# Kernel optimization log

Measured on AMD Instinct MI355X. Metric: run time of the kernel, lower is better.

The kernel has to match this reference:

```python
"""Hybrid autoregressive decoder trunk: 2 interleaved layers (S5 diagonal SSM, then MoBA block-sparse attention).

Each layer: h += 1/2 * SwiGLU(RMSNorm(h)); h += Mixer_i(RMSNorm(h)); h += 1/2 * SwiGLU(RMSNorm(h)).
Layer i uses token mixer (i mod 2): 0 -> S5 diagonal state-space layer, 1 -> MoBA attention.
Input x: (BATCH, SEQ, D_MODEL) float32. Output: (BATCH, SEQ, D_MODEL).
"""
import math
import jax, jax.numpy as jnp
from jax import lax

D_MODEL = 1024
BATCH = 1
SEQ = 16384
DEPTH = 2

N_MIXERS = 2
N_A = (DEPTH + 1) // N_MIXERS
N_B = DEPTH // N_MIXERS

S5_WIDTH = D_MODEL
S5_GROUP = 16
S5_GROUPS = S5_WIDTH // S5_GROUP
S5_STATE = 64
S5_CHUNK = 128
S5_DT_MIN = 1e-3
S5_DT_MAX = 1e-1

N_HEADS = 8
HEAD_DIM = D_MODEL // N_HEADS
ATTN_WIDTH = N_HEADS * HEAD_DIM
MOBA_BLOCK = 256
MOBA_TOPK = 3
Q_BLOCK = 128
ROPE_THETA = 500000.0
ROT_DIM = HEAD_DIM // 4

D_FF = 2816
MACARON_WEIGHT = 0.5
EPS = 1e-6


def rms_norm(x, g):
    xf = x.astype(jnp.float32)
    y = xf * lax.rsqrt(jnp.mean(xf * xf, axis=-1, keepdims=True) + EPS)
    return (y * g.astype(jnp.float32)).astype(x.dtype)


def swiglu(h, w_gate, w_up, w_down):
    return (jax.nn.silu(h @ w_gate) * (h @ w_up)) @ w_down


def cmul(ar, ai, br, bi):
    return ar * br - ai * bi, ar * bi + ai * br


def s5_mixer(h, w_in, a_re, a_im, log_dt, b_re, b_im, c_re, c_im, d_skip, w_glu, w_out):
    f32 = jnp.float32
    bsz, seq, _ = h.shape
    u = (h @ w_in).astype(f32)
    dt = jnp.exp(log_dt.astype(f32))[:, None]
    a_re = a_re.astype(f32)
    a_im = a_im.astype(f32)
    mag = jnp.exp(a_re * dt)
    lam_re = mag * jnp.cos(a_im * dt)
    lam_im = mag * jnp.sin(a_im * dt)
    den = a_re * a_re + a_im * a_im
    num_re = lam_re - 1.0
    coef_re = (num_re * a_re + lam_im * a_im) / den
    coef_im = (lam_im * a_re - num_re * a_im) / den
    bb_re, bb_im = cmul(coef_re[..., None], coef_im[..., None], b_re.astype(f32), b_im.astype(f32))
    c_re = c_re.astype(f32)
    c_im = c_im.astype(f32)
    n_chunks = seq // S5_CHUNK
    u_chunks = u.reshape(bsz, n_chunks, S5_CHUNK, S5_GROUPS, S5_GROUP).transpose(1, 0, 2, 3, 4)
    lam_re_b = jnp.broadcast_to(lam_re, (bsz, S5_CHUNK, S5_GROUPS, S5_STATE))
    lam_im_b = jnp.broadcast_to(lam_im, (bsz, S5_CHUNK, S5_GROUPS, S5_STATE))

    def combine(left, right):
        a1r, a1i, b1r, b1i = left
        a2r, a2i, b2r, b2i = right
        ar, ai = cmul(a2r, a2i, a1r, a1i)
        br, bi = cmul(a2r, a2i, b1r, b1i)
        return ar, ai, br + b2r, bi + b2i

    def step(carry, u_c):
        h_re0, h_im0 = carry
        bu_re = jnp.einsum('bcgn,gpn->bcgp', u_c, bb_re)
        bu_im = jnp.einsum('bcgn,gpn->bcgp', u_c, bb_im)
        pr, pi, sr, si = lax.associative_scan(combine, (lam_re_b, lam_im_b, bu_re, bu_im), axis=1)
        cr, ci = cmul(pr, pi, h_re0[:, None], h_im0[:, None])
        st_re = sr + cr
        st_im = si + ci
        y = jnp.einsum('bcgp,gnp->bcgn', st_re, c_re) - jnp.einsum('bcgp,gnp->bcgn', st_im, c_im)
        return (st_re[:, -1], st_im[:, -1]), y

    init = (jnp.zeros((bsz, S5_GROUPS, S5_STATE), f32), jnp.zeros((bsz, S5_GROUPS, S5_STATE), f32))
    _, ys = lax.scan(step, init, u_chunks)
    y = ys.transpose(1, 0, 2, 3, 4).reshape(bsz, seq, S5_WIDTH) + d_skip.astype(f32) * u
    g = jax.nn.gelu(y)
    g = g * jax.nn.sigmoid(g @ w_glu.astype(f32))
    return g.astype(h.dtype) @ w_out


def partial_rope(x, cos, sin):
    half = ROT_DIM // 2
    x1 = x[..., :half]
    x2 = x[..., half:ROT_DIM]
    c = cos[None, :, None, :]
    s = sin[None, :, None, :]
    return jnp.concatenate([x1 * c - x2 * s, x2 * c + x1 * s, x[..., ROT_DIM:]], axis=-1)


def moba_mixer(h, w_qkv, q_gain, k_gain, w_out):
    f32 = jnp.float32
    bsz, seq, _ = h.shape
    qkv = (h @ w_qkv).reshape(bsz, seq, 3, N_HEADS, HEAD_DIM)
    q = rms_norm(qkv[:, :, 0], q_gain).astype(f32)
    k = rms_norm(qkv[:, :, 1], k_gain).astype(f32)
    v = qkv[:, :, 2].astype(f32)
    pos = jnp.arange(seq, dtype=f32)
    inv_freq = ROPE_THETA ** (-jnp.arange(0, ROT_DIM, 2, dtype=f32) / ROT_DIM)
    ang = pos[:, None] * inv_freq[None, :]
    cos, sin = jnp.cos(ang), jnp.sin(ang)
    q = partial_rope(q, cos, sin) * (HEAD_DIM ** -0.5)
    k = partial_rope(k, cos, sin)
    n_blocks = -(-seq // MOBA_BLOCK)
    pad = n_blocks * MOBA_BLOCK - seq
    k_pad = jnp.pad(k, ((0, 0), (0, pad), (0, 0), (0, 0)))
    v_pad = jnp.pad(v, ((0, 0), (0, pad), (0, 0), (0, 0)))
    k_blk = k_pad.reshape(bsz, n_blocks, MOBA_BLOCK, N_HEADS, HEAD_DIM)
    v_blk = v_pad.reshape(bsz, n_blocks, MOBA_BLOCK, N_HEADS, HEAD_DIM)
    k_mean = k_blk.mean(axis=2)
    k_bh = k_blk.transpose(0, 3, 1, 2, 4)
    v_bh = v_blk.transpose(0, 3, 1, 2, 4)
    top_k = min(MOBA_TOPK, n_blocks)
    b_idx = jnp.arange(bsz)[:, None, None]
    h_idx = jnp.arange(N_HEADS)[None, None, :]
    blk_ids = jnp.arange(n_blocks)

    def attend_chunk(c):
        start = c * Q_BLOCK
        q_c = lax.dynamic_slice_in_dim(q, start, Q_BLOCK, axis=1)
        q_pos = start + jnp.arange(Q_BLOCK)
        own = start // MOBA_BLOCK
        gate = jnp.einsum('bqhd,bnhd->bqhn', q_c, k_mean)
        gate = jnp.where(blk_ids < own, gate, -jnp.inf)
        _, sel = lax.top_k(gate, top_k)
        k_own = lax.dynamic_slice_in_dim(k_pad, own * MOBA_BLOCK, MOBA_BLOCK, axis=1)
        v_own = lax.dynamic_slice_in_dim(v_pad, own * MOBA_BLOCK, MOBA_BLOCK, axis=1)
        k_pos = own * MOBA_BLOCK + jnp.arange(MOBA_BLOCK)
        s_own = jnp.einsum('bqhd,bkhd->bqhk', q_c, k_own)
        causal = (k_pos[None, :] <= q_pos[:, None])[None, :, None, :]
        s_own = jnp.where(causal, s_own, -jnp.inf)
        scores = []
        for j in range(top_k):
            k_sel = k_bh[b_idx, h_idx, sel[..., j]]
            s_j = jnp.einsum('bqhd,bqhkd->bqhk', q_c, k_sel)
            scores.append(jnp.where(j < own, s_j, -jnp.inf))
        scores.append(s_own)
        p = jax.nn.softmax(jnp.concatenate(scores, axis=-1), axis=-1)
        p_parts = jnp.split(p, top_k + 1, axis=-1)
        out = jnp.einsum('bqhk,bkhd->bqhd', p_parts[-1], v_own)
        for j in range(top_k):
            v_sel = v_bh[b_idx, h_idx, sel[..., j]]
            out = out + jnp.einsum('bqhk,bqhkd->bqhd', p_parts[j], v_sel)
        return out

    outs = lax.map(attend_chunk, jnp.arange(seq // Q_BLOCK))
    o = outs.transpose(1, 0, 2, 3, 4).reshape(bsz, seq, ATTN_WIDTH).astype(h.dtype)
    return o @ w_out


def setup_inputs(seed: int = 0) -> dict:
    key = jax.random.key(seed)
    ks = jax.random.split(key, 24)
    f32 = jnp.float32
    nrm = lambda k, shape, scale: jax.random.normal(k, shape, f32) * scale
    x = nrm(ks[0], (BATCH, SEQ, D_MODEL), 1.0)
    ffn_norm = 1.0 + nrm(ks[1], (DEPTH, 2, D_MODEL), 0.02)
    ffn_w_gate = nrm(ks[2], (DEPTH, 2, D_MODEL, D_FF), D_MODEL ** -0.5)
    ffn_w_up = nrm(ks[3], (DEPTH, 2, D_MODEL, D_FF), D_MODEL ** -0.5)
    ffn_w_down = nrm(ks[4], (DEPTH, 2, D_FF, D_MODEL), D_FF ** -0.5)
    mix_norm = 1.0 + nrm(ks[5], (DEPTH, D_MODEL), 0.02)
    s5_w_in = nrm(ks[6], (N_A, D_MODEL, S5_WIDTH), D_MODEL ** -0.5)
    s5_a_re = -0.5 + nrm(ks[7], (N_A, S5_GROUPS, S5_STATE), 0.01)
    s5_a_im = math.pi * jnp.arange(S5_STATE, dtype=f32)[None, None, :] + nrm(ks[8], (N_A, S5_GROUPS, S5_STATE), 0.01)
    s5_log_dt = jax.random.uniform(ks[9], (N_A, S5_GROUPS), f32, math.log(S5_DT_MIN), math.log(S5_DT_MAX))
    s5_b_re = nrm(ks[10], (N_A, S5_GROUPS, S5_STATE, S5_GROUP), (2 * S5_GROUP) ** -0.5)
    s5_b_im = nrm(ks[11], (N_A, S5_GROUPS, S5_STATE, S5_GROUP), (2 * S5_GROUP) ** -0.5)
    s5_c_re = nrm(ks[12], (N_A, S5_GROUPS, S5_GROUP, S5_STATE), S5_STATE ** -0.5)
    s5_c_im = nrm(ks[13], (N_A, S5_GROUPS, S5_GROUP, S5_STATE), S5_STATE ** -0.5)
    s5_d = nrm(ks[14], (N_A, S5_WIDTH), 1.0)
    s5_w_glu = nrm(ks[15], (N_A, S5_WIDTH, S5_WIDTH), S5_WIDTH ** -0.5)
    s5_w_out = nrm(ks[16], (N_A, S5_WIDTH, D_MODEL), S5_WIDTH ** -0.5)
    moba_w_qkv = nrm(ks[17], (N_B, D_MODEL, 3 * ATTN_WIDTH), D_MODEL ** -0.5)
    moba_q_norm = 1.0 + nrm(ks[18], (N_B, HEAD_DIM), 0.02)
    moba_k_norm = 1.0 + nrm(ks[19], (N_B, HEAD_DIM), 0.02)
    moba_w_out = nrm(ks[20], (N_B, ATTN_WIDTH, D_MODEL), ATTN_WIDTH ** -0.5)
    return {'x': x, 'ffn_norm': ffn_norm, 'ffn_w_gate': ffn_w_gate, 'ffn_w_up': ffn_w_up,
            'ffn_w_down': ffn_w_down, 'mix_norm': mix_norm, 's5_w_in': s5_w_in,
            's5_a_re': s5_a_re, 's5_a_im': s5_a_im, 's5_log_dt': s5_log_dt,
            's5_b_re': s5_b_re, 's5_b_im': s5_b_im, 's5_c_re': s5_c_re, 's5_c_im': s5_c_im,
            's5_d': s5_d, 's5_w_glu': s5_w_glu, 's5_w_out': s5_w_out,
            'moba_w_qkv': moba_w_qkv, 'moba_q_norm': moba_q_norm, 'moba_k_norm': moba_k_norm,
            'moba_w_out': moba_w_out}


def reference(x, ffn_norm, ffn_w_gate, ffn_w_up, ffn_w_down, mix_norm, s5_w_in,
              s5_a_re, s5_a_im, s5_log_dt, s5_b_re, s5_b_im, s5_c_re, s5_c_im,
              s5_d, s5_w_glu, s5_w_out, moba_w_qkv, moba_q_norm, moba_k_norm, moba_w_out):
    h = x
    for layer in range(DEPTH):
        h = h + MACARON_WEIGHT * swiglu(rms_norm(h, ffn_norm[layer, 0]), ffn_w_gate[layer, 0],
                                        ffn_w_up[layer, 0], ffn_w_down[layer, 0])
        hn = rms_norm(h, mix_norm[layer])
        i = layer // N_MIXERS
        if layer % N_MIXERS == 0:
            h = h + s5_mixer(hn, s5_w_in[i], s5_a_re[i], s5_a_im[i], s5_log_dt[i], s5_b_re[i],
                             s5_b_im[i], s5_c_re[i], s5_c_im[i], s5_d[i], s5_w_glu[i], s5_w_out[i])
        else:
            h = h + moba_mixer(hn, moba_w_qkv[i], moba_q_norm[i], moba_k_norm[i], moba_w_out[i])
        h = h + MACARON_WEIGHT * swiglu(rms_norm(h, ffn_norm[layer, 1]), ffn_w_gate[layer, 1],
                                        ffn_w_up[layer, 1], ffn_w_down[layer, 1])
    return h
```

## Files before the change

### kernel.hip

```cpp
#include <hip/hip_runtime.h>
#include <hip/hip_cooperative_groups.h>
#include <cstdio>
#include <cmath>
namespace cg = cooperative_groups;

#define LAS __attribute__((address_space(3)))
typedef unsigned short bf16_t;
typedef short bf16x8 __attribute__((ext_vector_type(8)));
typedef float f32x4 __attribute__((ext_vector_type(4)));
typedef float f32x16 __attribute__((ext_vector_type(16)));
typedef unsigned u32x4 __attribute__((ext_vector_type(4)));
typedef unsigned u32x2 __attribute__((ext_vector_type(2)));

constexpr int S = 16384, DM = 1024, FF = 2816, NH = 8;
constexpr float EPS = 1e-6f;
constexpr size_t MiB = 1048576;
constexpr size_t SZ_GU = (size_t)2 * FF * DM * 2, SZ_D = (size_t)DM * FF * 2, SZ_SQ = (size_t)DM * DM * 2, SZ_QKV = (size_t)3 * DM * DM * 2;
constexpr size_t W1_GU0 = 0, W1_D0 = W1_GU0 + SZ_GU, W1_QKV = W1_D0 + SZ_D, W1_MO = W1_QKV + SZ_QKV, W1_GU1 = W1_MO + SZ_SQ, W1_D1 = W1_GU1 + SZ_GU;
constexpr size_t WS_HB = 41 * MiB;
constexpr size_t WS_SMALL = 73 * MiB;
constexpr size_t WS_KMEAN = WS_SMALL;
constexpr size_t WS_CNT = WS_SMALL + 256 * 1024;
constexpr size_t WS_MSH = WS_CNT + 4096;
constexpr size_t WS_LPART = WS_SMALL + 512 * 1024;
// ... 347 lines not shown
    if (stage == 2) { float2* rope = (float2*)(ws + WS_ROPE);
        for (int i = widx * 64 + lane; i < S * 16; i += nw * 64) { const float ang = (float)(i >> 4) * p->invf[i & 15]; rope[i] = make_float2(cosf(ang), sinf(ang)); } }
}
__device__ __forceinline__ void phase_prep(KP p, unsigned char* shm) {
    const int tid = mytid(), wave = tid >> 6, lane = tid & 63;
    const int gw = mybid() * 8 + wave, NGW = gridDim.x * 8;
    unsigned char* ws = p->ws;
    prep_weights(p, shm, 0, gw, NGW);
    float* rowss = (float*)(ws + WS_SSP); bf16_t* hb = (bf16_t*)(ws + WS_HB);
    for (int row0 = gw * 4; row0 < S; row0 += NGW * 4) {
        f32x4 xv[4][4];
#pragma unroll
        for (int q = 0; q < 4; ++q)
#pragma unroll
            for (int j = 0; j < 4; ++j) xv[q][j] = __builtin_nontemporal_load(((const f32x4*)(p->x + (size_t)(row0 + q) * DM) + lane) + 64 * j);
#pragma unroll
        for (int q = 0; q < 4; ++q) { const int row = row0 + q; float s = 0.f;
#pragma unroll
            for (int j = 0; j < 4; ++j) { const f32x4 v = xv[q][j]; s += v[0] * v[0] + v[1] * v[1] + v[2] * v[2] + v[3] * v[3];
                u32x2 o; o.x = cvt_pk_bf16(v[0], v[1]); o.y = cvt_pk_bf16(v[2], v[3]); *((u32x2*)(hb + (size_t)row * DM) + lane + 64 * j) = o; }
            s = wave_sum(s); if (lane < 16) rowss[(size_t)row * 16 + lane] = lane == 0 ? s : 0.f; }
    }
    if (mybid() == 0) {
        ((int*)(ws + WS_CNT))[tid] = 0;
        if (wave == 0) { float a = fmaxf(fabsf(p->q_gain[lane]), fabsf(p->q_gain[lane + 64])), b = fmaxf(fabsf(p->k_gain[lane]), fabsf(p->k_gain[lane + 64]));
#pragma unroll
            for (int o = 1; o < 64; o <<= 1) { a = fmaxf(a, __shfl_xor(a, o)); b = fmaxf(b, __shfl_xor(b, o)); }
            if (lane == 0) *(float*)(ws + WS_MSH) = 16.322231146f * a * b;   }
    }
}

__device__ __forceinline__ void s5_lambda(KP p, int g, int P, float& lr, float& li, float& cr, float& ci) {
    const float dt = expf(p->log_dt[g]); const float are = p->a_re[g * 64 + P], aim = p->a_im[g * 64 + P];
    const float mag = expf(are * dt), ang = aim * dt; lr = mag * cosf(ang); li = mag * sinf(ang);
    const float den = are * are + aim * aim, nre = lr - 1.f; cr = (nre * are + li * aim) / den; ci = (li * are - nre * aim) / den;
}
template <bool MAIN>
__device__ __forceinline__ void phase_s5_scan(KP p, unsigned char* shm) {
    const int tid = mytid(), wave = tid >> 6, lane = tid & 63, half = lane >> 5, sc = lane & 31;
    unsigned char* wl = shm + wave * (32 * 272);
    const int gw = mybid() * 8 + wave, NGW = gridDim.x * 8;
    const bf16_t* U = (const bf16_t*)(p->ws + WS_U); bf16_t* G = (bf16_t*)(p->ws + WS_G);
    float2* EEND = (float2*)(p->ws + WS_EEND); const float2* CARRY = (const float2*)(p->ws + WS_CARRY);
    const int g = gw & 63;
    float lr[2], li[2], xr[2], xi[2]; bf16x8 Bre[2], Bim[2];
#pragma unroll
        for (int s = 0; s < 2; ++s) {
            const int P = sc + 32 * s; float cr, ci; s5_lambda(p, g, P, lr[s], li[s], cr, ci);
            const f32x4* br = (const f32x4*)(p->b_re + ((size_t)(g * 64 + P) * 16 + half * 8)); const f32x4* bi = (const f32x4*)(p->b_im + ((size_t)(g * 64 + P) * 16 + half * 8));
            const f32x4 r0 = br[0], r1 = br[1], i0 = bi[0], i1 = bi[1];
            u32x4 a, b;
            a.x = cvt_pk_bf16(cr * r0[0] - ci * i0[0], cr * r0[1] - ci * i0[1]); a.y = cvt_pk_bf16(cr * r0[2] - ci * i0[2], cr * r0[3] - ci * i0[3]);
            a.z = cvt_pk_bf16(cr * r1[0] - ci * i1[0], cr * r1[1] - ci * i1[1]); a.w = cvt_pk_bf16(cr * r1[2] - ci * i1[2], cr * r1[3] - ci * i1[3]);
            b.x = cvt_pk_bf16(cr * i0[0] + ci * r0[0], cr * i0[1] + ci * r0[1]); b.y = cvt_pk_bf16(cr * i0[2] + ci * r0[2], cr * i0[3] + ci * r0[3]);
            b.z = cvt_pk_bf16(cr * i1[0] + ci * r1[0], cr * i1[1] + ci * r1[1]); b.w = cvt_pk_bf16(cr * i1[2] + ci * r1[2], cr * i1[3] + ci * r1[3]);
            Bre[s] = __builtin_bit_cast(bf16x8, a); Bim[s] = __builtin_bit_cast(bf16x8, b);
        }
        bf16x8 Cm[4]; float dsk[4];
        if (MAIN) {
            const int ch = lane & 15, q8 = lane >> 4; const float* cre = p->c_re + (size_t)(g * 16 + ch) * 64; const float* cim = p->c_im + (size_t)(g * 16 + ch) * 64;
#pragma unroll
            for (int ks = 0; ks < 4; ++ks) { const int s0 = ks * 8 + q8 * 2; u32x4 v;
                v.x = cvt_pk_bf16(cre[s0], cre[s0 + 32]); v.y = cvt_pk_bf16(-cim[s0], -cim[s0 + 32]); v.z = cvt_pk_bf16(cre[s0 + 1], cre[s0 + 33]); v.w = cvt_pk_bf16(-cim[s0 + 1], -cim[s0 + 33]);
                Cm[ks] = __builtin_bit_cast(bf16x8, v); }
#pragma unroll
            for (int j = 0; j < 4; ++j) dsk[j] = p->s5_d[g * 16 + q8 * 4 + j];
        }
    for (int cp = gw >> 6; cp < 128; cp += NGW >> 6) {
#pragma unroll
        for (int s = 0; s < 2; ++s) { if (MAIN) { const float2 c = CARRY[(size_t)(2 * cp + half) * 4096 + g * 64 + sc + 32 * s]; xr[s] = c.x; xi[s] = c.y; } else { xr[s] = 0.f; xi[s] = 0.f; } }
        const int ar = lane & 31, ahf = (ar >> 2) & 1, aidx = ((ar >> 3) << 2) | (ar & 3);
        bf16x8 apre[4]; u32x2 upre4[4][2];
#pragma unroll
        for (int i = 0; i < 4; ++i) { apre[i] = *(const bf16x8*)(U + (size_t)((2 * cp + ahf) * 64 + 16 * i + aidx) * DM + g * 16 + half * 8);
            if (MAIN) {
#pragma unroll
                for (int th = 0; th < 2; ++th) upre4[i][th] = *(const u32x2*)(U + (size_t)((2 * cp + th) * 64 + 16 * i + (lane & 15)) * DM + g * 16 + (lane >> 4) * 4); } }
#pragma unroll
        for (int i = 0; i < 4; ++i) {
            const bf16x8 a = apre[i];
            f32x16 are[2], aim[2];
#pragma unroll
            for (int s = 0; s < 2; ++s) { f32x16 z;
#pragma unroll
                for (int j = 0; j < 16; ++j) z[j] = 0.f;
                are[s] = __builtin_amdgcn_mfma_f32_32x32x16_bf16(a, Bre[s], z, 0, 0, 0); aim[s] = __builtin_amdgcn_mfma_f32_32x32x16_bf16(a, Bim[s], z, 0, 0, 0); }
#pragma unroll
            for (int j = 0; j < 16; ++j) {
#pragma unroll
                for (int s = 0; s < 2; ++s) { const float nr = lr[s] * xr[s] - li[s] * xi[s] + are[s][j], ni = lr[s] * xi[s] + li[s] * xr[s] + aim[s][j]; xr[s] = nr; xi[s] = ni; }
                if (MAIN) { u32x2 o; o.x = cvt_pk_bf16(xr[0], xr[1]); o.y = cvt_pk_bf16(xi[0], xi[1]); *(u32x2*)(wl + (half * 16 + j) * 272 + sc * 8) = o; }
            }
            if (MAIN) {
                wave_lds_sync();
                const int q8 = lane >> 4, tk = lane & 15;
#pragma unroll
                for (int th = 0; th < 2; ++th) {
                    f32x4 y = (f32x4){0.f, 0.f, 0.f, 0.f};
#pragma unroll
                    for (int ks = 0; ks < 4; ++ks) { const bf16x8 bfrag = *(const bf16x8*)(wl + (th * 16 + tk) * 272 + ks * 64 + q8 * 16); y = __builtin_amdgcn_mfma_f32_16x16x32_bf16(Cm[ks], bfrag, y, 0, 0, 0); }
                    const size_t idx = (size_t)((2 * cp + th) * 64 + 16 * i + tk) * DM + g * 16 + q8 * 4;
                    const u32x2 uu = upre4[i][th];
                    const float y0 = gelu_tanh(y[0] + dsk[0] * bf_lo(uu.x)), y1 = gelu_tanh(y[1] + dsk[1] * bf_hi(uu.x)), y2 = gelu_tanh(y[2] + dsk[2] * bf_lo(uu.y)), y3 = gelu_tanh(y[3] + dsk[3] * bf_hi(uu.y));
                    u32x2 o; o.x = cvt_pk_bf16(y0, y1); o.y = cvt_pk_bf16(y2, y3); *(u32x2*)(G + idx) = o;
                }
                wave_lds_sync();
            }
        }
        if (!MAIN) {
#pragma unroll
            for (int s = 0; s < 2; ++s) EEND[(size_t)(2 * cp + half) * 4096 + g * 64 + sc + 32 * s] = make_float2(xr[s], xi[s]);
        }
    }
}
__device__ __forceinline__ void phase_s5_carry(KP p, unsigned char* shm) {
    const int tid = mytid(), cl = tid & 31, seg = tid >> 5;
    const float2* EEND = (const float2*)(p->ws + WS_EEND); float2* CARRY = (float2*)(p->ws + WS_CARRY);
    float2* segend = (float2*)shm;
    for (int it = mybid(); it < 128; it += gridDim.x) {
        const int chn = it * 32 + cl; float lr, li, cr, ci; s5_lambda(p, chn >> 6, chn & 63, lr, li, cr, ci);
#pragma unroll
        for (int k = 0; k < 6; ++k) { const float a = lr * lr - li * li, b = 2.f * lr * li; lr = a; li = b; }
        float2 e[16];
#pragma unroll
        for (int i = 0; i < 16; ++i) e[i] = EEND[(size_t)(seg * 16 + i) * 4096 + chn];
        float xr = 0.f, xi = 0.f;
#pragma unroll
        for (int i = 0; i < 16; ++i) { const float nr = lr * xr - li * xi + e[i].x, ni = lr * xi + li * xr + e[i].y; xr = nr; xi = ni; }
        __syncthreads();
        segend[seg * 32 + cl] = make_float2(xr, xi);
        __syncthreads();
        float sr = lr, si = li;
#pragma unroll
        for (int k = 0; k < 4; ++k) { const float a = sr * sr - si * si, b = 2.f * sr * si; sr = a; si = b; }
        xr = 0.f; xi = 0.f;
        for (int s2 = 0; s2 < seg; ++s2) { const float2 v = segend[s2 * 32 + cl]; const float nr = sr * xr - si * xi + v.x, ni = sr * xi + si * xr + v.y; xr = nr; xi = ni; }
#pragma unroll
        for (int i = 0; i < 16; ++i) { CARRY[(size_t)(seg * 16 + i) * 4096 + chn] = make_float2(xr, xi); const float nr = lr * xr - li * xi + e[i].x, ni = lr * xi + li * xr + e[i].y; xr = nr; xi = ni; }
    }
}

__device__ __forceinline__ int list_off(int h, int n) { return h * 516096 + 256 * (63 * n - (n * (n - 1)) / 2); }
__device__ __forceinline__ void phase_qknorm(KP p, unsigned char* shm) {
    const int tid = mytid(), wave = tid >> 6, lane = tid & 63;
    const bf16_t* QRAW = (const bf16_t*)(p->ws + WS_QRAW); const bf16_t* VRAW = (const bf16_t*)(p->ws + WS_VRAW);
    bf16_t* QN = (bf16_t*)p->out; bf16_t* KN = (bf16_t*)(p->ws + WS_KN); bf16_t* VT = (bf16_t*)(p->ws + WS_VT); float* KMEAN = (float*)(p->ws + WS_KMEAN);
    const f32x4* ROPE = (const f32x4*)(p->ws + WS_ROPE);
    float* red = (float*)(shm + 256 * 272);
    const float gq0 = p->q_gain[2 * lane], gq1 = p->q_gain[2 * lane + 1], gk0 = p->k_gain[2 * lane], gk1 = p->k_gain[2 * lane + 1];
    for (int it = mybid(); it < 512; it += gridDim.x) {
        const int h = it & 7, n = it >> 3;
        float ka0 = 0.f, ka1 = 0.f;
        const size_t base = ((size_t)h * S + n * 256 + wave * 32) * 128 + 2 * lane;
        unsigned qv[4], kv[4]; f32x4 cs[4];
#pragma unroll
        for (int j = 0; j < 4; ++j) { qv[j] = __builtin_nontemporal_load((const unsigned*)(QRAW + base + (size_t)j * 128)); kv[j] = __builtin_nontemporal_load((const unsigned*)(KN + base + (size_t)j * 128)); cs[j] = ROPE[(size_t)(n * 256 + wave * 32 + j) * 8 + (lane & 7)]; }
        for (int g4 = 0; g4 < 8; ++g4) {
            unsigned qn_[4], kn_[4]; f32x4 cn_[4];
            if (g4 < 7) {
#pragma unroll
                for (int j = 0; j < 4; ++j) { const int rr = (g4 + 1) * 4 + j; qn_[j] = __builtin_nontemporal_load((const unsigned*)(QRAW + base + (size_t)rr * 128)); kn_[j] = __builtin_nontemporal_load((const unsigned*)(KN + base + (size_t)rr * 128)); cn_[j] = ROPE[(size_t)(n * 256 + wave * 32 + rr) * 8 + (lane & 7)]; }
            }
#pragma unroll
            for (int j = 0; j < 4; ++j) {
                const size_t idx = base + (size_t)(g4 * 4 + j) * 128;
                float q0 = bf_lo(qv[j]), q1 = bf_hi(qv[j]), k0 = bf_lo(kv[j]), k1 = bf_hi(kv[j]);
                const float rq = rsqrtf(wave_sum(q0 * q0 + q1 * q1) * (1.f / 128.f) + EPS), rk = rsqrtf(wave_sum(k0 * k0 + k1 * k1) * (1.f / 128.f) + EPS);
                q0 *= rq * gq0; q1 *= rq * gq1; k0 *= rk * gk0; k1 *= rk * gk1;
                const float pq0 = __shfl_xor(q0, 8), pq1 = __shfl_xor(q1, 8), pk0 = __shfl_xor(k0, 8), pk1 = __shfl_xor(k1, 8);
                if (lane < 16) {
                    const float c0 = cs[j][0], s0 = cs[j][1], c1 = cs[j][2], s1 = cs[j][3];
                    const float sg = lane < 8 ? -1.f : 1.f;
                    q0 = q0 * c0 + sg * pq0 * s0; q1 = q1 * c1 + sg * pq1 * s1; k0 = k0 * c0 + sg * pk0 * s0; k1 = k1 * c1 + sg * pk1 * s1;
                }
                *(unsigned*)(QN + idx) = cvt_pk_bf16(q0 * 0.1275174308f, q1 * 0.1275174308f);
                *(unsigned*)(KN + idx) = cvt_pk_bf16(k0, k1);
                ka0 += k0; ka1 += k1;
            }
#pragma unroll
            for (int j = 0; j < 4; ++j) { qv[j] = qn_[j]; kv[j] = kn_[j]; cs[j] = cn_[j]; }
        }
        __syncthreads();
        red[wave * 128 + 2 * lane] = ka0; red[wave * 128 + 2 * lane + 1] = ka1;
#pragma unroll
        for (int ps = 0; ps < 8; ++ps) { const int off = (ps * 512 + tid) * 16, key = off >> 8, cb = off & 255;
            *(u32x4*)(shm + key * 272 + cb) = __builtin_nontemporal_load((const u32x4*)((const unsigned char*)(VRAW + ((size_t)h * S + n * 256) * 128) + off)); }
        __syncthreads();
        if (tid < 128) { float s = 0.f;
#pragma unroll
            for (int w = 0; w < 8; ++w) s += red[w * 128 + tid];
            KMEAN[(size_t)(h * 64 + n) * 128 + tid] = s * (1.f / 256.f); }
        { const int d = tid & 127, kq = tid >> 7;
#pragma unroll
            for (int j = 0; j < 8; ++j) { unsigned short e[8];
#pragma unroll
                for (int k = 0; k < 8; ++k) e[k] = *(const unsigned short*)(shm + (kq * 64 + 8 * j + k) * 272 + d * 2);
                u32x4 o; o.x = e[0] | ((unsigned)e[1] << 16); o.y = e[2] | ((unsigned)e[3] << 16); o.z = e[4] | ((unsigned)e[5] << 16); o.w = e[6] | ((unsigned)e[7] << 16);
                *(u32x4*)(VT + ((size_t)(h * 64 + n) * 128 + d) * 256 + kq * 64 + 8 * j) = o; } }
    }
}
__device__ __forceinline__ void phase_gate(KP p, unsigned char* shm) {
    const int tid = mytid(), wave = tid >> 6, lane = tid & 63, qc = lane & 15, q4 = lane >> 4;
    const bf16_t* QN = (const bf16_t*)p->out; const float* KMEAN = (const float*)(p->ws + WS_KMEAN);
    int* CNT = (int*)(p->ws + WS_CNT); unsigned* LISTS = (unsigned*)(p->ws + WS_LISTS);
    int* cntl = (int*)shm; int* basel = cntl + 64;
    for (int it = mybid(); it < 1024; it += gridDim.x) {
        const int h = it & 7, c = it >> 3, own = c >> 1;
        __syncthreads();
        if (tid < 64) cntl[tid] = 0;
        __syncthreads();
        const int row = c * 128 + wave * 16 + qc;
        bf16x8 Qf[4];
#pragma unroll
        for (int ks = 0; ks < 4; ++ks) Qf[ks] = *(const bf16x8*)(QN + ((size_t)h * S + row) * 128 + ks * 32 + q4 * 8);
        const int nbt = (own + 15) >> 4;
        f32x4 gacc[4];
#pragma unroll
        for (int bt = 0; bt < 4; ++bt) {
            gacc[bt] = (f32x4){0.f, 0.f, 0.f, 0.f};
            if (bt < nbt) {
#pragma unroll
                for (int ks = 0; ks < 4; ++ks) {
                    const f32x4* kp = (const f32x4*)(KMEAN + (size_t)(h * 64 + bt * 16 + qc) * 128 + ks * 32 + q4 * 8); const f32x4 a = kp[0], b = kp[1];
                    u32x4 hi; hi.x = cvt_pk_bf16(a[0], a[1]); hi.y = cvt_pk_bf16(a[2], a[3]); hi.z = cvt_pk_bf16(b[0], b[1]); hi.w = cvt_pk_bf16(b[2], b[3]);
                    u32x4 lo; lo.x = cvt_pk_bf16(a[0] - bf_lo(hi.x), a[1] - bf_hi(hi.x)); lo.y = cvt_pk_bf16(a[2] - bf_lo(hi.y), a[3] - bf_hi(hi.y));
                    lo.z = cvt_pk_bf16(b[0] - bf_lo(hi.z), b[1] - bf_hi(hi.z)); lo.w = cvt_pk_bf16(b[2] - bf_lo(hi.w), b[3] - bf_hi(hi.w));
                    gacc[bt] = __builtin_amdgcn_mfma_f32_16x16x32_bf16(__builtin_bit_cast(bf16x8, hi), Qf[ks], gacc[bt], 0, 0, 0);
                    gacc[bt] = __builtin_amdgcn_mfma_f32_16x16x32_bf16(__builtin_bit_cast(bf16x8, lo), Qf[ks], gacc[bt], 0, 0, 0);
                }
            }
        }
        const float NINF = -__builtin_inff();
        float v0 = NINF, v1 = NINF, v2 = NINF; int i0 = 1000 + q4, i1 = 2000 + q4, i2 = 3000 + q4;
#pragma unroll
        for (int bt = 0; bt < 4; ++bt)
#pragma unroll
            for (int j = 0; j < 4; ++j) { const int n = bt * 16 + q4 * 4 + j; const float v = gacc[bt][j];
                if (n < own) {
                    if (v > v0) { v2 = v1; i2 = i1; v1 = v0; i1 = i0; v0 = v; i0 = n; }
                    else if (v > v1) { v2 = v1; i2 = i1; v1 = v; i1 = n; }
                    else if (v > v2) { v2 = v; i2 = n; } } }
        int sel[3];
#pragma unroll
        for (int j = 0; j < 3; ++j) { float bv = v0; int bi = i0;
#pragma unroll
            for (int o = 16; o < 64; o <<= 1) { const float ov = __shfl_xor(bv, o); const int oi = __shfl_xor(bi, o); if (ov > bv || (ov == bv && oi < bi)) { bv = ov; bi = oi; } }
            sel[j] = bi; if (bi == i0) { v0 = v1; i0 = i1; v1 = v2; i1 = i2; v2 = NINF; i2 = 4000 + q4; } }
        const int ns = own < 3 ? own : 3; int lpos[3] = {0, 0, 0};
        if (q4 == 0) {
#pragma unroll
            for (int j = 0; j < 3; ++j) if (j < ns) lpos[j] = atomicAdd(&cntl[sel[j]], 1);
        }
        __syncthreads();
        if (tid < 64) { const int cn = cntl[tid]; if (cn > 0) basel[tid] = atomicAdd(&CNT[h * 64 + tid], cn); }
        __syncthreads();
        if (q4 == 0) {
#pragma unroll
            for (int j = 0; j < 3; ++j) if (j < ns) LISTS[list_off(h, sel[j]) + basel[sel[j]] + lpos[j]] = ((unsigned)row << 2) | (unsigned)j;
        }
    }
}
struct AttnItem { int h, n, tile, cnt; };
template <bool OWN>
__device__ __forceinline__ AttnItem attn_decode(int it, const int* pre, const int* cnts) {
    AttnItem a;
    if (OWN) { a.h = it & 7; a.n = it >> 3; a.tile = a.n; a.cnt = 0; }
    else { int lo = 0, hi = 511; while (lo < hi) { const int mid = (lo + hi + 1) >> 1; if (pre[mid] <= it) lo = mid; else hi = mid - 1; }
        a.h = lo >> 6; a.n = lo & 63; a.tile = it - pre[lo]; a.cnt = cnts[lo]; }
    return a;
}
template <bool OWN>
__device__ __forceinline__ void phase_attn(KP p, unsigned char* shm) {
    const int tid = mytid(), wave = tid >> 6, lane = tid & 63, qc = lane & 15, q4 = lane >> 4;
    const bf16_t* QN = (const bf16_t*)p->out; const bf16_t* KN = (const bf16_t*)(p->ws + WS_KN); const bf16_t* VT = (const bf16_t*)(p->ws + WS_VT);
    bf16_t* OPART = (bf16_t*)(p->ws + WS_OPART); float* LPART = (float*)(p->ws + WS_LPART); const unsigned* LISTS = (const unsigned*)(p->ws + WS_LISTS);
    const float Msh = *(const float*)(p->ws + WS_MSH);
    unsigned char* Kl = shm; unsigned char* Vl = shm + 256 * 272;
    int* pre = (int*)(shm + 256 * 272 + 128 * 528); int* cnts = pre + 516;
    int total = 512;
    if (!OWN) {
        const int* CNT = (const int*)(p->ws + WS_CNT);
        const int mycnt = CNT[tid]; cnts[tid] = mycnt;
        pre[tid + 1] = (mycnt + 255) >> 8; if (tid == 0) pre[0] = 0;
        __syncthreads();
        for (int o = 1; o < 512; o <<= 1) { const int v = pre[tid + 1] + (tid >= o ? pre[tid + 1 - o] : 0); __syncthreads(); pre[tid + 1] = v; __syncthreads(); }
        total = pre[512];
    }
    const int G = gridDim.x;
    int it = mybid();
    if (!OWN && G == 256) it = ((it >> 5) << 5) | ((it & 7) << 2) | ((it >> 3) & 3);
    if (it >= total) return;
    AttnItem cur = attn_decode<OWN>(it, pre, cnts);
    const int r0 = wave * 32 + qc;
    unsigned ecur[2] = {0u, 0u}, enext[2] = {0u, 0u};
    if (!OWN) {
#pragma unroll
        for (int gq = 0; gq < 2; ++gq) { const int idx = cur.tile * 256 + r0 + 16 * gq; ecur[gq] = idx < cur.cnt ? (LISTS[list_off(cur.h, cur.n) + idx] | 0x80000000u) : 0u; }
        if (it + G < total) { const AttnItem nx = attn_decode<OWN>(it + G, pre, cnts);
#pragma unroll
            for (int gq = 0; gq < 2; ++gq) { const int i2 = nx.tile * 256 + r0 + 16 * gq; enext[gq] = i2 < nx.cnt ? (LISTS[list_off(nx.h, nx.n) + i2] | 0x80000000u) : 0u; } }
    }
    u32x4 kv[12]; bf16x8 Qf[2][4];
    {
#pragma unroll
        for (int gq = 0; gq < 2; ++gq) { const int qrow = OWN ? cur.tile * 256 + r0 + 16 * gq : (int)((ecur[gq] & 0x7fffffffu) >> 2);
#pragma unroll
            for (int ks = 0; ks < 4; ++ks) Qf[gq][ks] = *(const bf16x8*)(QN + ((size_t)cur.h * S + qrow) * 128 + ks * 32 + q4 * 8); }
        const unsigned char* kg_ = (const unsigned char*)(KN + ((size_t)cur.h * S + cur.n * 256) * 128); const unsigned char* vg_ = (const unsigned char*)(VT + (size_t)(cur.h * 64 + cur.n) * 128 * 256);
#pragma unroll
        for (int ps = 0; ps < 8; ++ps) { kv[ps] = *(const u32x4*)(kg_ + (ps * 512 + tid) * 16); if (ps < 4) kv[8 + ps] = *(const u32x4*)(vg_ + (ps * 512 + tid) * 16); } }
    for (;;) {
        __syncthreads();
        { u32x4 v2[4]; const unsigned char* vg_ = (const unsigned char*)(VT + (size_t)(cur.h * 64 + cur.n) * 128 * 256);
#pragma unroll
            for (int ps = 0; ps < 4; ++ps) v2[ps] = *(const u32x4*)(vg_ + ((4 + ps) * 512 + tid) * 16);
#pragma unroll
            for (int ps = 0; ps < 8; ++ps) { const int off = (ps * 512 + tid) * 16; *(u32x4*)(Kl + (off >> 8) * 272 + (off & 255)) = kv[ps]; if (ps < 4) *(u32x4*)(Vl + (off >> 9) * 528 + (off & 511)) = kv[8 + ps]; }
#pragma unroll
            for (int ps = 0; ps < 4; ++ps) { const int off = ((4 + ps) * 512 + tid) * 16; *(u32x4*)(Vl + (off >> 9) * 528 + (off & 511)) = v2[ps]; } }
        __syncthreads();
        const int itn = it + G; const bool has_next = itn < total;
        AttnItem nxt = cur; unsigned enn[2] = {0u, 0u};
        if (has_next) {
            nxt = attn_decode<OWN>(itn, pre, cnts);
            const unsigned char* kg_ = (const unsigned char*)(KN + ((size_t)nxt.h * S + nxt.n * 256) * 128); const unsigned char* vg_ = (const unsigned char*)(VT + (size_t)(nxt.h * 64 + nxt.n) * 128 * 256);
#pragma unroll
            for (int ps = 0; ps < 8; ++ps) { kv[ps] = *(const u32x4*)(kg_ + (ps * 512 + tid) * 16); if (ps < 4) kv[8 + ps] = *(const u32x4*)(vg_ + (ps * 512 + tid) * 16); }
            if (!OWN && itn + G < total) { const AttnItem n2 = attn_decode<OWN>(itn + G, pre, cnts);
#pragma unroll
                for (int gq = 0; gq < 2; ++gq) { const int i2 = n2.tile * 256 + r0 + 16 * gq; enn[gq] = i2 < n2.cnt ? (LISTS[list_off(n2.h, n2.n) + i2] | 0x80000000u) : 0u; } }
        }
        const int h = cur.h, n = cur.n;
        int qrow[2];
#pragma unroll
        for (int gq = 0; gq < 2; ++gq) qrow[gq] = OWN ? cur.tile * 256 + r0 + 16 * gq : (int)((ecur[gq] & 0x7fffffffu) >> 2);
        float lsum[2] = {0.f, 0.f}; f32x4 o[2][8];
#pragma unroll
        for (int gq = 0; gq < 2; ++gq)
#pragma unroll
            for (int dt = 0; dt < 8; ++dt) o[gq][dt] = (f32x4){0.f, 0.f, 0.f, 0.f};
        const int kg_end = OWN ? wave + 1 : ((cur.tile * 256 + wave * 32 < cur.cnt) ? 8 : 0);
#pragma unroll 2
        for (int kg = 0; kg < kg_end; ++kg) {
            f32x4 sa[2], sb[2];
#pragma unroll
            for (int gq = 0; gq < 2; ++gq) { sa[gq] = (f32x4){-Msh, -Msh, -Msh, -Msh}; sb[gq] = sa[gq]; }
            const int key_a = kg * 32 + (qc >> 2) * 8 + (qc & 3);
#pragma unroll
            for (int ks = 0; ks < 4; ++ks) { const bf16x8 Ka = *(const bf16x8*)(Kl + key_a * 272 + (ks * 32 + q4 * 8) * 2), Kb = *(const bf16x8*)(Kl + (key_a + 4) * 272 + (ks * 32 + q4 * 8) * 2);
#pragma unroll
                for (int gq = 0; gq < 2; ++gq) { sa[gq] = __builtin_amdgcn_mfma_f32_16x16x32_bf16(Ka, Qf[gq][ks], sa[gq], 0, 0, 0); sb[gq] = __builtin_amdgcn_mfma_f32_16x16x32_bf16(Kb, Qf[gq][ks], sb[gq], 0, 0, 0); } }
            bf16x8 P[2];
#pragma unroll
            for (int gq = 0; gq < 2; ++gq) {
                float pv[8];
#pragma unroll
                for (int j = 0; j < 4; ++j) { pv[j] = __builtin_amdgcn_exp2f(sa[gq][j]); pv[4 + j] = __builtin_amdgcn_exp2f(sb[gq][j]); }
                if (OWN) {
#pragma unroll
                    for (int j = 0; j < 8; ++j) { const int kpos = n * 256 + kg * 32 + q4 * 8 + j; if (kpos > qrow[gq]) pv[j] = 0.f; }
                }
#pragma unroll
                for (int j = 0; j < 8; ++j) lsum[gq] += pv[j];
                u32x4 pk; pk.x = cvt_pk_bf16(pv[0], pv[1]); pk.y = cvt_pk_bf16(pv[2], pv[3]); pk.z = cvt_pk_bf16(pv[4], pv[5]); pk.w = cvt_pk_bf16(pv[6], pv[7]);
                P[gq] = __builtin_bit_cast(bf16x8, pk);
            }
#pragma unroll
            for (int dt = 0; dt < 8; ++dt) { const bf16x8 Vf = *(const bf16x8*)(Vl + (dt * 16 + qc) * 528 + (kg * 32 + q4 * 8) * 2);
#pragma unroll
                for (int gq = 0; gq < 2; ++gq) o[gq][dt] = __builtin_amdgcn_mfma_f32_16x16x32_bf16(Vf, P[gq], o[gq][dt], 0, 0, 0); }
        }
        if (has_next) {
#pragma unroll
            for (int gq = 0; gq < 2; ++gq) { const int qr = OWN ? nxt.tile * 256 + r0 + 16 * gq : (int)((enext[gq] & 0x7fffffffu) >> 2);
#pragma unroll
                for (int ks = 0; ks < 4; ++ks) Qf[gq][ks] = *(const bf16x8*)(QN + ((size_t)nxt.h * S + qr) * 128 + ks * 32 + q4 * 8); }
        }
#pragma unroll
        for (int gq = 0; gq < 2; ++gq) {
            float ls = lsum[gq]; ls += __shfl_xor(ls, 16); ls += __shfl_xor(ls, 32);
            const int qr = qrow[gq];
            if (OWN) {
                const int own = n, ns = own < 3 ? own : 3;
                for (int s = 0; s < ns; ++s) { ls += LPART[((size_t)qr * 8 + h) * 3 + s];
#pragma unroll
                    for (int dt = 0; dt < 8; ++dt) { const u32x2 v = __builtin_nontemporal_load((const u32x2*)(OPART + (((size_t)qr * 3 + s) * 8 + h) * 128 + dt * 16 + q4 * 4)); o[gq][dt][0] += bf_lo(v.x); o[gq][dt][1] += bf_hi(v.x); o[gq][dt][2] += bf_lo(v.y); o[gq][dt][3] += bf_hi(v.y); } }
                const float inv = 1.f / ls;
#pragma unroll
                for (int dt = 0; dt < 8; ++dt) { u32x2 v; v.x = cvt_pk_bf16(o[gq][dt][0] * inv, o[gq][dt][1] * inv); v.y = cvt_pk_bf16(o[gq][dt][2] * inv, o[gq][dt][3] * inv); *(u32x2*)(OPART + (((size_t)qr * 3) * 8 + h) * 128 + dt * 16 + q4 * 4) = v; }
            } else if ((ecur[gq] >> 31) != 0u) {
                const int slot = (int)(ecur[gq] & 3u);
#pragma unroll
                for (int dt = 0; dt < 8; ++dt) { u32x2 v; v.x = cvt_pk_bf16(o[gq][dt][0] * 1.f, o[gq][dt][1] * 1.f); v.y = cvt_pk_bf16(o[gq][dt][2] * 1.f, o[gq][dt][3] * 1.f); *(u32x2*)(OPART + (((size_t)qr * 3 + slot) * 8 + h) * 128 + dt * 16 + q4 * 4) = v; }
                if (q4 == 0) LPART[((size_t)qr * 8 + h) * 3 + slot] = ls;
            }
        }
        if (!has_next) break;
        it = itn; cur = nxt;
#pragma unroll
        for (int gq = 0; gq < 2; ++gq) { ecur[gq] = enext[gq]; enext[gq] = enn[gq]; }
    }
}

#define XB_TMO      128
#define XB_XCNT(j)  (256  + 64 * (j))
#define XB_XSUB(j)  (1280 + 64 * (j))
#define XB_XGEN(j)  (2304 + 64 * (j))
#define XB_TOP      3328
#define XB_TOPGEN   3392
#define XCD_BAR_WORDS 3456
#define XB_SPIN_CAP (1u << 18)
__device__ __forceinline__ unsigned xb_ld(unsigned* p)              { return __hip_atomic_load(p, __ATOMIC_RELAXED, __HIP_MEMORY_SCOPE_AGENT); }
__device__ __forceinline__ unsigned xb_add(unsigned* p, unsigned v) { return __hip_atomic_fetch_add(p, v, __ATOMIC_RELAXED, __HIP_MEMORY_SCOPE_AGENT); }
__device__ __forceinline__ unsigned xb_xcc_id() { return (unsigned)__builtin_amdgcn_s_getreg((3 << 11) | 20) & 0xFu; }
#define XB_SPIN(cond, bar) do { unsigned _sp = 0; while (cond) { __builtin_amdgcn_s_sleep(1); \
    if ((++_sp & 255u) == 0u) { if (xb_ld(&(bar)[XB_TMO])) break; if (_sp > XB_SPIN_CAP) { atomicAdd(&(bar)[XB_TMO], 1u); break; } } } } while (0)
struct XcdBarrier { unsigned* bar; unsigned x; volatile LAS unsigned* st; };
__device__ __forceinline__ void xcd_barrier_post(unsigned* bar) { if (threadIdx.x == 0) (void)xb_add(&bar[XB_XCNT(xb_xcc_id())], 1u); }
__device__ __forceinline__ void xcd_barrier_complete(unsigned* bar, unsigned x, unsigned& nloc, unsigned& nx) {
    const unsigned G = gridDim.x * gridDim.y * gridDim.z;
    unsigned sum, cnt, mine, sp = 0u;
    for (;;) {
        sum = 0u; cnt = 0u; mine = 0u;
#pragma unroll
        for (unsigned j = 0; j < 16; ++j) { const unsigned c = xb_ld(&bar[XB_XCNT(j)]); sum += c; cnt += (c > 0u) ? 1u : 0u; mine = (j == x) ? c : mine; }
        if (sum == G) break;
        __builtin_amdgcn_s_sleep(1);
        if ((++sp & 255u) == 0u) { if (xb_ld(&bar[XB_TMO])) break; if (sp > XB_SPIN_CAP) { atomicAdd(&bar[XB_TMO], 1u); break; } }
    }
    nloc = mine > 0u ? mine : 1u; nx = cnt > 0u ? cnt : 1u;
}
__device__ __forceinline__ void xcd_barrier(unsigned* bar_, volatile LAS unsigned* st_) {
    asm volatile("s_waitcnt vmcnt(0)" ::: "memory");
    __syncthreads();
    if (threadIdx.x == 0) {
        unsigned* bar = bar_; XcdBarrier b; b.bar = bar_; b.x = xb_xcc_id(); b.st = st_;
        __builtin_amdgcn_s_waitcnt(0);
        unsigned nloc = b.st[0], nx = b.st[1];
        if (nloc == 0u) { xcd_barrier_complete(bar, b.x, nloc, nx); b.st[0] = nloc; b.st[1] = nx; }
        const unsigned old = xb_add(&bar[XB_XSUB(b.x)], 1u);
        const unsigned gen = old / nloc;
        if (old + 1u == (gen + 1u) * nloc) {
            __builtin_amdgcn_fence(__ATOMIC_RELEASE, "agent");
            asm volatile("s_waitcnt vmcnt(0)" ::: "memory");
            const unsigned og = xb_add(&bar[XB_TOP], 1u);
            const unsigned tg = og / nx;
            if (og + 1u == (tg + 1u) * nx) xb_add(&bar[XB_TOPGEN], 1u);
            else XB_SPIN(xb_ld(&bar[XB_TOPGEN]) == tg, bar);
            __builtin_amdgcn_fence(__ATOMIC_ACQUIRE, "agent");
            xb_add(&bar[XB_XGEN(b.x)], 1u);
            asm volatile("s_waitcnt vmcnt(0)" ::: "memory");
        } else {
            XB_SPIN(xb_ld(&bar[XB_XGEN(b.x)]) == gen, bar);
            __builtin_amdgcn_fence(__ATOMIC_ACQUIRE, "agent");
            asm volatile("s_waitcnt vmcnt(0)" ::: "memory");
        }
    }
    __syncthreads();
}

__global__ void __launch_bounds__(512, 2) mk_fwd(Params p_unused) {
    extern __shared__ __attribute__((aligned(16))) unsigned char shm[];
    cg::grid_group grid = cg::this_grid();
    volatile LAS unsigned* xst = (volatile LAS unsigned*)((LAS unsigned char*)shm + (LDS_BYTES - 16));
    if (threadIdx.x == 0) { xst[0] = 0u; xst[1] = 0u; }
    __syncthreads();
    { KP p0 = (KP)__builtin_amdgcn_kernarg_segment_ptr(); unsigned* bw = (unsigned*)(p0->ws + WS_BAR);
      if (blockIdx.x == 0) for (int i = threadIdx.x; i < XCD_BAR_WORDS; i += 512) bw[i] = 0u; }
    int rep = 0; (void)rep;
    for (int ph = 0; ph <= 20; ++ph) {
        KP p = (KP)__builtin_amdgcn_kernarg_segment_ptr(); asm volatile("" : "+s"(p));
        unsigned char* ws = p->ws;
        float* rowss = (float*)(ws + WS_SSP); bf16_t* HB = (bf16_t*)(ws + WS_HB);
        switch (ph) {
        case 0: phase_prep(p, shm); break;
        case 1: case 9: case 11: case 19: {
            const int f = ph == 1 ? 0 : (ph == 9 ? 1 : (ph == 11 ? 2 : 3));
            const size_t wo = f == 0 ? W0_GU0 : (f == 1 ? W0_GU1 : (f == 2 ? W1_GU0 : W1_GU1));
            pg8::Gemm g{HB, (const bf16_t*)(ws + wo), S, 2 * FF, DM, DM}; pg8::StaticOrder so; so.init(S, 2 * FF, gridDim.x, mybid());
            const int pm0 = rs_table_build(shm, rowss, 2 * FF);
            EpiGU e{(bf16_t*)(ws + WS_ACT), rowss, (const float*)(shm + RS_LDS_OFF), pm0};
            pg8::gemm_phase(( LAS unsigned char*)shm, g, so, e);
            if (ph != 19) {
                const int stage = ph == 1 ? 1 : (ph == 9 ? 2 : 3); const int c = mybid(), wv = mytid() >> 6;
                if (gridDim.x == 256) { if (c >= 128) prep_weights(p, shm, stage, (c - 128) * 8 + wv, 1024); }
                else prep_weights(p, shm, stage, c * 8 + wv, gridDim.x * 8);
            } } break;
        case 2: case 10: case 12: case 20: case 8: case 18: {
            const bf16_t* A; const bf16_t* Bt; int K, lda; float w = 0.5f; int so_i;
            if (ph == 2) { A = (const bf16_t*)(ws + WS_ACT); Bt = (const bf16_t*)(ws + W0_D0); K = FF; lda = FF; so_i = 1; }
            else if (ph == 10) { A = (const bf16_t*)(ws + WS_ACT); Bt = (const bf16_t*)(ws + W0_D1); K = FF; lda = FF; so_i = 3; }
            else if (ph == 12) { A = (const bf16_t*)(ws + WS_ACT); Bt = (const bf16_t*)(ws + W1_D0); K = FF; lda = FF; so_i = 4; }
            else if (ph == 20) { A = (const bf16_t*)(ws + WS_ACT); Bt = (const bf16_t*)(ws + W1_D1); K = FF; lda = FF; so_i = -1; }
            else if (ph == 8) { A = (const bf16_t*)(ws + WS_U); Bt = (const bf16_t*)(ws + W0_OUT); K = DM; lda = DM; w = 1.f; so_i = 2; }
            else { A = (const bf16_t*)(ws + WS_OPART); Bt = (const bf16_t*)(ws + W1_MO); K = DM; lda = 3 * DM; w = 1.f; so_i = 5; }
            pg8::Gemm g{A, Bt, S, DM, K, lda}; pg8::StaticOrder so; so.init(S, DM, gridDim.x, mybid());
            EpiRes e{so_i >= 0 ? nullptr : p->out, HB, rowss, w};
            pg8::gemm_phase((LAS unsigned char*)shm, g, so, e); } break;
        case 3: { pg8::Gemm g{HB, (const bf16_t*)(ws + W0_IN), S, DM, DM, DM}; pg8::StaticOrder so; so.init(S, DM, gridDim.x, mybid());
            const int pm0 = rs_table_build(shm, rowss, DM);
            EpiU e{(bf16_t*)(ws + WS_U), rowss, (const float*)(shm + RS_LDS_OFF), pm0}; pg8::gemm_phase((LAS unsigned char*)shm, g, so, e); } break;
        case 4: phase_s5_scan<false>(p, shm); break;
        case 5: phase_s5_carry(p, shm); break;
        case 6: phase_s5_scan<true>(p, shm); break;
        case 7: { pg8::Gemm g{(const bf16_t*)(ws + WS_G), (const bf16_t*)(ws + W0_GLU), S, DM, DM, DM}; pg8::StaticOrder so; so.init(S, DM, gridDim.x, mybid());
            EpiGLU e{(const bf16_t*)(ws + WS_G), (bf16_t*)(ws + WS_U)}; pg8::gemm_phase((LAS unsigned char*)shm, g, so, e); } break;
        case 13: { pg8::Gemm g{HB, (const bf16_t*)(ws + W1_QKV), S, 3 * DM, DM, DM}; pg8::StaticOrder so; so.init(S, 3 * DM, gridDim.x, mybid());
            const int pm0 = rs_table_build(shm, rowss, 3 * DM);
            EpiQKV e{ws, rowss, (const float*)(shm + RS_LDS_OFF), pm0}; pg8::gemm_phase((LAS unsigned char*)shm, g, so, e); } break;
        case 14: phase_qknorm(p, shm); break;
        case 15: phase_gate(p, shm); break;
        case 16: phase_attn<false>(p, shm); break;
        case 17: phase_attn<true>(p, shm); break;
        }
        if (ph == 0) { grid.sync(); xcd_barrier_post((unsigned*)(ws + WS_BAR)); } else if (ph < 20) xcd_barrier((unsigned*)(ws + WS_BAR), xst);
#ifdef PROBE_PH
        if (ph == PROBE_PH && rep < PROBE_N) { ++rep; --ph; }
#endif
#ifdef PROBE_SYNC
        if (ph == 0) for (int k = 0; k < PROBE_SYNC; ++k) xcd_barrier((unsigned*)(ws + WS_BAR), xst);
#endif
    }
}

extern "C" void kernel_launch(void* const* d_in, const int* in_sizes, int n_in, void* d_out, int out_size, void* d_ws, size_t ws_size, hipStream_t stream) {
    static int grid_blocks = 0;
    if (!grid_blocks) {
        int dev = 0, cus = 0, per_cu = 0;
        (void)hipGetDevice(&dev);
        (void)hipDeviceGetAttribute(&cus, hipDeviceAttributeMultiprocessorCount, dev);
        (void)hipFuncSetAttribute((const void*)mk_fwd, hipFuncAttributeMaxDynamicSharedMemorySize, LDS_BYTES);
        (void)hipOccupancyMaxActiveBlocksPerMultiprocessor(&per_cu, (const void*)mk_fwd, 512, LDS_BYTES);
        if (per_cu < 1) per_cu = 1;
        grid_blocks = cus * per_cu;
        grid_blocks -= grid_blocks % 8;
        if (ws_size < 254 * MiB) fprintf(stderr, "kernel_launch: workspace too small: %zu\n", ws_size);
    }
    Params p{};
    const float** pp = (const float**)&p;
    for (int i = 0; i < 21; ++i) pp[i] = (const float*)d_in[i];
    p.out = (float*)d_out; p.ws = (unsigned char*)d_ws;
    for (int k = 0; k < 16; ++k) p.invf[k] = (float)pow(500000.0, -(double)k / 16.0);
    void* args[] = {&p};
    hipError_t e = hipLaunchCooperativeKernel((const void*)mk_fwd, dim3(grid_blocks), dim3(512), args, LDS_BYTES, stream);
    if (e != hipSuccess) fprintf(stderr, "cooperative launch failed: %s (grid %d)\n", hipGetErrorString(e), grid_blocks);
}
```

Before: 1.767 ms.

## Give attention blocks contiguous work ranges and reuse staged K/V tiles

The non-owned MoBA attention phase now gives each block a contiguous range of work items instead of a strided, XCD-swizzled assignment. When consecutive items target the same key block, the LDS K/V fill and its global prefetch are skipped. The qknorm phase doubles its prefetch depth from 4 to 8 rows, and several nontemporal loads become plain loads so they can use the cache. The cost is more registers in qknorm, and contiguous ranges may balance load less evenly and lose the XCD locality the old swizzle gave.

```diff
diff --git a/kernel.hip b/kernel.hip
--- a/kernel.hip
+++ b/kernel.hip
@@ -523,18 +523,18 @@
         const int h = it & 7, n = it >> 3;
         float ka0 = 0.f, ka1 = 0.f;
         const size_t base = ((size_t)h * S + n * 256 + wave * 32) * 128 + 2 * lane;
-        unsigned qv[4], kv[4]; f32x4 cs[4];
-#pragma unroll
-        for (int j = 0; j < 4; ++j) { qv[j] = __builtin_nontemporal_load((const unsigned*)(QRAW + base + (size_t)j * 128)); kv[j] = __builtin_nontemporal_load((const unsigned*)(KN + base + (size_t)j * 128)); cs[j] = ROPE[(size_t)(n * 256 + wave * 32 + j) * 8 + (lane & 7)]; }
-        for (int g4 = 0; g4 < 8; ++g4) {
-            unsigned qn_[4], kn_[4]; f32x4 cn_[4];
-            if (g4 < 7) {
-#pragma unroll
-                for (int j = 0; j < 4; ++j) { const int rr = (g4 + 1) * 4 + j; qn_[j] = __builtin_nontemporal_load((const unsigned*)(QRAW + base + (size_t)rr * 128)); kn_[j] = __builtin_nontemporal_load((const unsigned*)(KN + base + (size_t)rr * 128)); cn_[j] = ROPE[(size_t)(n * 256 + wave * 32 + rr) * 8 + (lane & 7)]; }
-            }
-#pragma unroll
-            for (int j = 0; j < 4; ++j) {
-                const size_t idx = base + (size_t)(g4 * 4 + j) * 128;
+        unsigned qv[8], kv[8]; f32x4 cs[8];
+#pragma unroll
+        for (int j = 0; j < 8; ++j) { qv[j] = *(const unsigned*)(QRAW + base + (size_t)j * 128); kv[j] = *(const unsigned*)(KN + base + (size_t)j * 128); cs[j] = ROPE[(size_t)(n * 256 + wave * 32 + j) * 8 + (lane & 7)]; }
+        for (int g4 = 0; g4 < 4; ++g4) {
+            unsigned qn_[8], kn_[8]; f32x4 cn_[8];
+            if (g4 < 3) {
+#pragma unroll
+                for (int j = 0; j < 8; ++j) { const int rr = (g4 + 1) * 8 + j; qn_[j] = *(const unsigned*)(QRAW + base + (size_t)rr * 128); kn_[j] = *(const unsigned*)(KN + base + (size_t)rr * 128); cn_[j] = ROPE[(size_t)(n * 256 + wave * 32 + rr) * 8 + (lane & 7)]; }
+            }
+#pragma unroll
+            for (int j = 0; j < 8; ++j) {
+                const size_t idx = base + (size_t)(g4 * 8 + j) * 128;
                 float q0 = bf_lo(qv[j]), q1 = bf_hi(qv[j]), k0 = bf_lo(kv[j]), k1 = bf_hi(kv[j]);
                 const float rq = rsqrtf(wave_sum(q0 * q0 + q1 * q1) * (1.f / 128.f) + EPS), rk = rsqrtf(wave_sum(k0 * k0 + k1 * k1) * (1.f / 128.f) + EPS);
                 q0 *= rq * gq0; q1 *= rq * gq1; k0 *= rk * gk0; k1 *= rk * gk1;
@@ -549,13 +549,13 @@
                 ka0 += k0; ka1 += k1;
             }
 #pragma unroll
-            for (int j = 0; j < 4; ++j) { qv[j] = qn_[j]; kv[j] = kn_[j]; cs[j] = cn_[j]; }
+            for (int j = 0; j < 8; ++j) { qv[j] = qn_[j]; kv[j] = kn_[j]; cs[j] = cn_[j]; }
         }
         __syncthreads();
         red[wave * 128 + 2 * lane] = ka0; red[wave * 128 + 2 * lane + 1] = ka1;
 #pragma unroll
         for (int ps = 0; ps < 8; ++ps) { const int off = (ps * 512 + tid) * 16, key = off >> 8, cb = off & 255;
-            *(u32x4*)(shm + key * 272 + cb) = __builtin_nontemporal_load((const u32x4*)((const unsigned char*)(VRAW + ((size_t)h * S + n * 256) * 128) + off)); }
+            *(u32x4*)(shm + key * 272 + cb) = *(const u32x4*)((const unsigned char*)(VRAW + ((size_t)h * S + n * 256) * 128) + off); }
         __syncthreads();
         if (tid < 128) { float s = 0.f;
 #pragma unroll
@@ -658,16 +658,18 @@
         total = pre[512];
     }
     const int G = gridDim.x;
-    int it = mybid();
-    if (!OWN && G == 256) it = ((it >> 5) << 5) | ((it & 7) << 2) | ((it >> 3) & 3);
-    if (it >= total) return;
+    const int ipb = OWN ? 1 : (total + G - 1) / G;
+    const int step = OWN ? G : 1;
+    int it = OWN ? mybid() : mybid() * ipb;
+    const int it_end = OWN ? total : (it + ipb < total ? it + ipb : total);
+    if (it >= it_end) return;
     AttnItem cur = attn_decode<OWN>(it, pre, cnts);
     const int r0 = wave * 32 + qc;
     unsigned ecur[2] = {0u, 0u}, enext[2] = {0u, 0u};
     if (!OWN) {
 #pragma unroll
         for (int gq = 0; gq < 2; ++gq) { const int idx = cur.tile * 256 + r0 + 16 * gq; ecur[gq] = idx < cur.cnt ? (LISTS[list_off(cur.h, cur.n) + idx] | 0x80000000u) : 0u; }
-        if (it + G < total) { const AttnItem nx = attn_decode<OWN>(it + G, pre, cnts);
+        if (it + step < it_end) { const AttnItem nx = attn_decode<OWN>(it + step, pre, cnts);
 #pragma unroll
             for (int gq = 0; gq < 2; ++gq) { const int i2 = nx.tile * 256 + r0 + 16 * gq; enext[gq] = i2 < nx.cnt ? (LISTS[list_off(nx.h, nx.n) + i2] | 0x80000000u) : 0u; } }
     }
@@ -680,7 +682,9 @@
         const unsigned char* kg_ = (const unsigned char*)(KN + ((size_t)cur.h * S + cur.n * 256) * 128); const unsigned char* vg_ = (const unsigned char*)(VT + (size_t)(cur.h * 64 + cur.n) * 128 * 256);
 #pragma unroll
         for (int ps = 0; ps < 8; ++ps) { kv[ps] = *(const u32x4*)(kg_ + (ps * 512 + tid) * 16); if (ps < 4) kv[8 + ps] = *(const u32x4*)(vg_ + (ps * 512 + tid) * 16); } }
+    bool fill = true;
     for (;;) {
+        if (fill) {
         __syncthreads();
         { u32x4 v2[4]; const unsigned char* vg_ = (const unsigned char*)(VT + (size_t)(cur.h * 64 + cur.n) * 128 * 256);
 #pragma unroll
@@ -690,14 +694,17 @@
 #pragma unroll
             for (int ps = 0; ps < 4; ++ps) { const int off = ((4 + ps) * 512 + tid) * 16; *(u32x4*)(Vl + (off >> 9) * 528 + (off & 511)) = v2[ps]; } }
         __syncthreads();
-        const int itn = it + G; const bool has_next = itn < total;
-        AttnItem nxt = cur; unsigned enn[2] = {0u, 0u};
+        }
+        const int itn = it + step; const bool has_next = itn < it_end;
+        AttnItem nxt = cur; unsigned enn[2] = {0u, 0u}; bool same = false;
         if (has_next) {
             nxt = attn_decode<OWN>(itn, pre, cnts);
+            same = !OWN && nxt.h == cur.h && nxt.n == cur.n;
             const unsigned char* kg_ = (const unsigned char*)(KN + ((size_t)nxt.h * S + nxt.n * 256) * 128); const unsigned char* vg_ = (const unsigned char*)(VT + (size_t)(nxt.h * 64 + nxt.n) * 128 * 256);
-#pragma unroll
-            for (int ps = 0; ps < 8; ++ps) { kv[ps] = *(const u32x4*)(kg_ + (ps * 512 + tid) * 16); if (ps < 4) kv[8 + ps] = *(const u32x4*)(vg_ + (ps * 512 + tid) * 16); }
-            if (!OWN && itn + G < total) { const AttnItem n2 = attn_decode<OWN>(itn + G, pre, cnts);
+            if (!same) {
+#pragma unroll
+                for (int ps = 0; ps < 8; ++ps) { kv[ps] = *(const u32x4*)(kg_ + (ps * 512 + tid) * 16); if (ps < 4) kv[8 + ps] = *(const u32x4*)(vg_ + (ps * 512 + tid) * 16); } }
+            if (!OWN && itn + step < it_end) { const AttnItem n2 = attn_decode<OWN>(itn + step, pre, cnts);
 #pragma unroll
                 for (int gq = 0; gq < 2; ++gq) { const int i2 = n2.tile * 256 + r0 + 16 * gq; enn[gq] = i2 < n2.cnt ? (LISTS[list_off(n2.h, n2.n) + i2] | 0x80000000u) : 0u; } }
         }
@@ -755,7 +762,7 @@
                 const int own = n, ns = own < 3 ? own : 3;
                 for (int s = 0; s < ns; ++s) { ls += LPART[((size_t)qr * 8 + h) * 3 + s];
 #pragma unroll
-                    for (int dt = 0; dt < 8; ++dt) { const u32x2 v = __builtin_nontemporal_load((const u32x2*)(OPART + (((size_t)qr * 3 + s) * 8 + h) * 128 + dt * 16 + q4 * 4)); o[gq][dt][0] += bf_lo(v.x); o[gq][dt][1] += bf_hi(v.x); o[gq][dt][2] += bf_lo(v.y); o[gq][dt][3] += bf_hi(v.y); } }
+                    for (int dt = 0; dt < 8; ++dt) { const u32x2 v = *(const u32x2*)(OPART + (((size_t)qr * 3 + s) * 8 + h) * 128 + dt * 16 + q4 * 4); o[gq][dt][0] += bf_lo(v.x); o[gq][dt][1] += bf_hi(v.x); o[gq][dt][2] += bf_lo(v.y); o[gq][dt][3] += bf_hi(v.y); } }
                 const float inv = 1.f / ls;
 #pragma unroll
                 for (int dt = 0; dt < 8; ++dt) { u32x2 v; v.x = cvt_pk_bf16(o[gq][dt][0] * inv, o[gq][dt][1] * inv); v.y = cvt_pk_bf16(o[gq][dt][2] * inv, o[gq][dt][3] * inv); *(u32x2*)(OPART + (((size_t)qr * 3) * 8 + h) * 128 + dt * 16 + q4 * 4) = v; }
@@ -767,7 +774,7 @@
             }
         }
         if (!has_next) break;
-        it = itn; cur = nxt;
+        it = itn; cur = nxt; fill = !same;
 #pragma unroll
         for (int gq = 0; gq < 2; ++gq) { ecur[gq] = enext[gq]; enext[gq] = enn[gq]; }
     }
```

Result: faster. 1.726 ms (median of 2 runs) (-2.4%).
